# Optimization experiments

Measured on AMD Instinct MI355X. Metric: run time of the kernel, lower is better.

The kernel has to match this reference:

```python
import math
import jax, jax.numpy as jnp
from jax import lax

D_MODEL = 1024
BATCH = 16
SEQ = 4096
DEPTH = 1

HEAD_DIM = 64
D_MIX = D_MODEL
A_HEADS = D_MIX // 2 // HEAD_DIM
A_KV = A_HEADS // 4
B_HEADS = D_MIX // 2 // HEAD_DIM
B_KV = B_HEADS // 4
D_A = A_HEADS * HEAD_DIM
D_B = B_HEADS * HEAD_DIM
KV_A = A_KV * HEAD_DIM
KV_B = B_KV * HEAD_DIM
N_HEADS_TOTAL = A_HEADS + B_HEADS
SWA_WINDOW = 128
ATTN_BLOCK = 128
CMP_LEN = 32
CMP_STRIDE = 16
CMP_HIDDEN = 256
SEL_LEN = 64
SEL_TOPK = 16
NSA_WINDOW = 512
NSA_Q_CHUNK = 32
N_NSA_BRANCHES = 3
N_BUCKETS = 32
MAX_DISTANCE = 128
FORCE_BONUS = 1e4
EPS = 1e-6
PROJ_SIZES = (D_A, KV_A, KV_A, D_A,
              D_B, KV_B, KV_B, KV_B, KV_B, KV_B, KV_B, D_B, B_HEADS * N_NSA_BRANCHES)
D_PROJ = sum(PROJ_SIZES)


def _split_points():
    pts, acc = [], 0
    for s in PROJ_SIZES[:-1]:
        acc += s
        pts.append(acc)
    return pts


def rms_norm(x, gain):
    xf = x.astype(jnp.float32)
    y = xf * lax.rsqrt(jnp.mean(xf * xf, -1, keepdims=True) + EPS)
    return (y * gain.astype(jnp.float32)).astype(x.dtype)


def qk_norm(t, gain):
    tf = t.astype(jnp.float32)
    return tf * lax.rsqrt(jnp.mean(tf * tf, -1, keepdims=True) + EPS) * gain.astype(jnp.float32)


def t5_bucket(dist):
    n = jnp.maximum(dist, 0)
    max_exact = N_BUCKETS // 2
    nf = jnp.maximum(n, 1).astype(jnp.float32)
    large = max_exact + (jnp.log(nf / max_exact) / math.log(MAX_DISTANCE / max_exact)
                         * (N_BUCKETS - max_exact)).astype(jnp.int32)
    large = jnp.minimum(large, N_BUCKETS - 1)
    return jnp.where(n < max_exact, n, large)


def masked_softmax(logits, mask, sink=None):
    z = jnp.where(mask, logits, -jnp.inf)
    m = jnp.max(z, -1, keepdims=True)
    if sink is not None:
        m = jnp.maximum(m, sink)
    m = jnp.where(jnp.isfinite(m), m, 0.0)
    e = jnp.where(mask, jnp.exp(z - m), 0.0)
    denom = jnp.sum(e, -1, keepdims=True)
    if sink is not None:
        denom = denom + jnp.exp(sink - m)
    return e / jnp.maximum(denom, 1e-30)


def banded_gqa(q, k, v, window, head_bias, sinks):
    Bn, S, H, D = q.shape
    G = k.shape[2]
    R = H // G
    nblk = S // ATTN_BLOCK
    span = window + ATTN_BLOCK
    kp = jnp.pad(k.astype(jnp.float32), ((0, 0), (window, 0), (0, 0), (0, 0)))
    vp = jnp.pad(v.astype(jnp.float32), ((0, 0), (window, 0), (0, 0), (0, 0)))
    qb = q.reshape(Bn, nblk, ATTN_BLOCK, G, R, D).transpose(1, 0, 2, 3, 4, 5)
    hb = head_bias.astype(jnp.float32)
    sink = None if sinks is None else sinks.astype(jnp.float32).reshape(G, R, 1, 1)
    q_off = jnp.arange(ATTN_BLOCK)
    k_off = jnp.arange(span)

    def block(args):
        qi, i = args
        start = i * ATTN_BLOCK
        kb = lax.dynamic_slice_in_dim(kp, start, span, axis=1)
        vb = lax.dynamic_slice_in_dim(vp, start, span, axis=1)
        t = start + q_off
        s = start - window + k_off
        dist = t[:, None] - s[None, :]
        mask = (dist >= 0) & (dist < window) & (s[None, :] >= 0)
        bias = hb[t5_bucket(dist)].reshape(ATTN_BLOCK, span, G, R).transpose(2, 3, 0, 1)
        logits = jnp.einsum('btgrd,bsgd->bgrts', qi, kb) + bias
        p = masked_softmax(logits, mask, sink)
        return jnp.einsum('bgrts,bsgd->btgrd', p, vb)

    out = lax.map(block, (qb, jnp.arange(nblk)))
    return out.transpose(1, 0, 2, 3, 4, 5).reshape(Bn, S, H, D)


def compress_blocks(t, pos, w1, w2):
    Bn, S, G, D = t.shape
    nc = (S - CMP_LEN) // CMP_STRIDE + 1
    idx = jnp.arange(nc)[:, None] * CMP_STRIDE + jnp.arange(CMP_LEN)[None, :]
    blocks = t[:, idx] + pos[None, None, :, None, :]
    flat = blocks.transpose(0, 1, 3, 2, 4).reshape(Bn, nc, G, CMP_LEN * D)
    return jax.nn.silu(flat @ w1) @ w2


def nsa_cmp_sel(q, k_cmp, v_cmp, k_sel, v_sel, head_bias):
    Bn, S, H, D = q.shape
    G = k_sel.shape[2]
    R = H // G
    nc = k_cmp.shape[1]
    ns = S // SEL_LEN
    topk = min(SEL_TOPK, ns)
    qc_len = NSA_Q_CHUNK
    nch = S // qc_len
    kc = k_cmp.astype(jnp.float32)
    vc = v_cmp.astype(jnp.float32)
    ks_b = k_sel.astype(jnp.float32).reshape(Bn, ns, SEL_LEN, G, D).transpose(0, 3, 1, 2, 4)
    vs_b = v_sel.astype(jnp.float32).reshape(Bn, ns, SEL_LEN, G, D).transpose(0, 3, 1, 2, 4)
    c_lo = jnp.arange(nc) * CMP_STRIDE
    c_end = c_lo + CMP_LEN - 1
    s_lo = jnp.arange(ns) * SEL_LEN
    overlap = jnp.clip(jnp.minimum(c_lo[:, None] + CMP_LEN, s_lo[None, :] + SEL_LEN)
                       - jnp.maximum(c_lo[:, None], s_lo[None, :]), 0, None).astype(jnp.float32) / CMP_LEN
    tbl = head_bias.astype(jnp.float32).reshape(N_BUCKETS, G, R).transpose(1, 0, 2)
    g_idx = jnp.arange(G)[None, :, None, None]
    blk = jnp.arange(ns)
    gather = jax.vmap(jax.vmap(lambda kb, ix: kb[ix]))
    qch = q.reshape(Bn, nch, qc_len, G, R, D).transpose(1, 0, 2, 3, 4, 5)

    def chunk(args):
        qi, i = args
        t = i * qc_len + jnp.arange(qc_len)
        logits_c = jnp.einsum('btgrd,bngd->bgrtn', qi, kc)
        p_c = masked_softmax(logits_c, c_end[None, :] <= t[:, None])
        o_cmp = jnp.einsum('bgrtn,bngd->btgrd', p_c, vc)
        imp = jnp.einsum('bgrtn,nj->bgtj', p_c, overlap)
        cur = t // SEL_LEN
        valid = blk[None, :] <= cur[:, None]
        forced = (blk[None, :] == 0) | (blk[None, :] == cur[:, None]) | (blk[None, :] == cur[:, None] - 1)
        score = jnp.where(valid, imp + jnp.where(forced, FORCE_BONUS, 0.0), -jnp.inf)
        _, sel = lax.top_k(score, topk)
        kg = gather(ks_b, sel).reshape(Bn, G, qc_len, topk * SEL_LEN, D)
        vg = gather(vs_b, sel).reshape(Bn, G, qc_len, topk * SEL_LEN, D)
        spos = (sel[..., None] * SEL_LEN + jnp.arange(SEL_LEN)).reshape(Bn, G, qc_len, topk * SEL_LEN)
        dist = t[None, None, :, None] - spos
        bias = tbl[g_idx, t5_bucket(dist)].transpose(0, 1, 4, 2, 3)
        logits_s = jnp.einsum('btgrd,bgtld->bgrtl', qi, kg) + bias
        p_s = masked_softmax(logits_s, (dist >= 0)[:, :, None])
        o_sel = jnp.einsum('bgrtl,bgtld->btgrd', p_s, vg)
        return o_cmp, o_sel

    o_cmp, o_sel = lax.map(chunk, (qch, jnp.arange(nch)))
    o_cmp = o_cmp.transpose(1, 0, 2, 3, 4, 5).reshape(Bn, S, H, D)
    o_sel = o_sel.transpose(1, 0, 2, 3, 4, 5).reshape(Bn, S, H, D)
    return o_cmp, o_sel


def hybrid_layer(x, c, w_ada, b_ada, norm_gain, w_in, b_nsa_gate, q_gain_a, k_gain_a, sinks,
                 q_gain_b, k_gain_cmp, k_gain_sel, k_gain_win, cmp_pos_k, cmp_pos_v,
                 w_cmp_k1, w_cmp_k2, w_cmp_v1, w_cmp_v2, w_out, rel_bias):
    Bn, S, _ = x.shape
    qscale = HEAD_DIM ** -0.5
    mod = jax.nn.silu(c) @ w_ada + b_ada
    shift, scale, gate = jnp.split(mod, 3, axis=-1)
    h = rms_norm(x, norm_gain) * (1 + scale[:, None, :]) + shift[:, None, :]
    proj = h @ w_in
    (q_a, k_a, v_a, z_a, q_b, kc, vc, ks, vs, kw, vw, z_b, g_b) = jnp.split(proj, _split_points(), axis=-1)
    heads = lambda t, n: t.reshape(Bn, S, n, HEAD_DIM)

    qa = qk_norm(heads(q_a, A_HEADS), q_gain_a) * qscale
    ka = qk_norm(heads(k_a, A_KV), k_gain_a)
    o_a = banded_gqa(qa, ka, heads(v_a, A_KV), SWA_WINDOW, rel_bias[:, :A_HEADS], sinks)

    bias_b = rel_bias[:, A_HEADS:]
    qb = qk_norm(heads(q_b, B_HEADS), q_gain_b) * qscale
    k_cmp = qk_norm(compress_blocks(heads(kc, B_KV), cmp_pos_k, w_cmp_k1, w_cmp_k2), k_gain_cmp)
    v_cmp = compress_blocks(heads(vc, B_KV), cmp_pos_v, w_cmp_v1, w_cmp_v2)
    k_sel = qk_norm(heads(ks, B_KV), k_gain_sel)
    k_win = qk_norm(heads(kw, B_KV), k_gain_win)
    o_cmp, o_sel = nsa_cmp_sel(qb, k_cmp, v_cmp, k_sel, heads(vs, B_KV), bias_b)
    o_win = banded_gqa(qb, k_win, heads(vw, B_KV), NSA_WINDOW, bias_b, None)
    gb = jax.nn.sigmoid((g_b + b_nsa_gate).astype(jnp.float32)).reshape(Bn, S, B_HEADS, N_NSA_BRANCHES, 1)
    o_b = gb[..., 0, :] * o_cmp + gb[..., 1, :] * o_sel + gb[..., 2, :] * o_win

    y = jnp.concatenate([o_a.reshape(Bn, S, D_A) * jax.nn.silu(z_a.astype(jnp.float32)),
                         o_b.reshape(Bn, S, D_B) * jax.nn.silu(z_b.astype(jnp.float32))], axis=-1)
    out = y.astype(x.dtype) @ w_out
    return x + gate[:, None, :] * out


def setup_inputs(seed: int = 0) -> dict:
    key = jax.random.key(seed)
    ks = jax.random.split(key, 24)
    nrm = lambda k, shape, s: jax.random.normal(k, shape, jnp.float32) * s
    gain = lambda k, shape: 1.0 + 0.1 * jax.random.normal(k, shape, jnp.float32)
    L = DEPTH
    return {
        "x": nrm(ks[0], (BATCH, SEQ, D_MODEL), 1.0),
        "c": nrm(ks[1], (BATCH, D_MODEL), 1.0),
        "w_ada": nrm(ks[2], (L, D_MODEL, 3 * D_MODEL), 0.5 * D_MODEL ** -0.5),
        "b_ada": nrm(ks[3], (L, 3 * D_MODEL), 0.01),
        "norm_gain": gain(ks[4], (L, D_MODEL)),
        "w_in": nrm(ks[5], (L, D_MODEL, D_PROJ), D_MODEL ** -0.5),
        "b_nsa_gate": nrm(ks[6], (L, B_HEADS * N_NSA_BRANCHES), 0.1),
        "q_gain_a": gain(ks[7], (L, HEAD_DIM)),
        "k_gain_a": gain(ks[8], (L, HEAD_DIM)),
        "sinks": nrm(ks[9], (L, A_HEADS), 1.0),
        "q_gain_b": gain(ks[10], (L, HEAD_DIM)),
        "k_gain_cmp": gain(ks[11], (L, HEAD_DIM)),
        "k_gain_sel": gain(ks[12], (L, HEAD_DIM)),
        "k_gain_win": gain(ks[13], (L, HEAD_DIM)),
        "cmp_pos_k": nrm(ks[14], (L, CMP_LEN, HEAD_DIM), 0.5),
        "cmp_pos_v": nrm(ks[15], (L, CMP_LEN, HEAD_DIM), 0.5),
        "w_cmp_k1": nrm(ks[16], (L, CMP_LEN * HEAD_DIM, CMP_HIDDEN), (CMP_LEN * HEAD_DIM) ** -0.5),
        "w_cmp_k2": nrm(ks[17], (L, CMP_HIDDEN, HEAD_DIM), CMP_HIDDEN ** -0.5),
        "w_cmp_v1": nrm(ks[18], (L, CMP_LEN * HEAD_DIM, CMP_HIDDEN), (CMP_LEN * HEAD_DIM) ** -0.5),
        "w_cmp_v2": nrm(ks[19], (L, CMP_HIDDEN, HEAD_DIM), CMP_HIDDEN ** -0.5),
        "w_out": nrm(ks[20], (L, D_MIX, D_MODEL), D_MIX ** -0.5),
        "rel_bias": nrm(ks[21], (N_BUCKETS, N_HEADS_TOTAL), 0.5),
    }


def reference(x, c, w_ada, b_ada, norm_gain, w_in, b_nsa_gate, q_gain_a, k_gain_a, sinks,
              q_gain_b, k_gain_cmp, k_gain_sel, k_gain_win, cmp_pos_k, cmp_pos_v,
              w_cmp_k1, w_cmp_k2, w_cmp_v1, w_cmp_v2, w_out, rel_bias):
    for l in range(DEPTH):
        x = hybrid_layer(x, c, w_ada[l], b_ada[l], norm_gain[l], w_in[l], b_nsa_gate[l],
                         q_gain_a[l], k_gain_a[l], sinks[l], q_gain_b[l], k_gain_cmp[l],
                         k_gain_sel[l], k_gain_win[l], cmp_pos_k[l], cmp_pos_v[l],
                         w_cmp_k1[l], w_cmp_k2[l], w_cmp_v1[l], w_cmp_v2[l], w_out[l], rel_bias)
    return x
```

## Files before the change

### kernel.hip

```cpp
#include <hip/hip_runtime.h>
#include <cstdio>
#include <cstdint>

#ifndef GEMM_ALIGN
#define GEMM_ALIGN true
#endif
#ifndef GEMM_SP2
#define GEMM_SP2 true
#endif
#ifndef N_LAUNCHES
#define N_LAUNCHES 1
#endif

#define DI __device__ __forceinline__
#define LAS __attribute__((address_space(3)))
typedef unsigned short bf16_t;
typedef short bf16x8 __attribute__((ext_vector_type(8)));
typedef short s16x4 __attribute__((ext_vector_type(4)));
typedef float f32x2 __attribute__((ext_vector_type(2)));
typedef float f32x4 __attribute__((ext_vector_type(4)));
typedef float f32x16 __attribute__((ext_vector_type(16)));
typedef unsigned u32x2 __attribute__((ext_vector_type(2)));
typedef unsigned u32x4 __attribute__((ext_vector_type(4)));
typedef __bf16 bf16x2v __attribute__((ext_vector_type(2)));
// ... 457 lines not shown
        const int tid = tid_, lane = tid & 63, w = tid >> 6, tok = lane & 15, kq = lane >> 4;
        const int b = rt >> 4;
        const float* shift = mod + b * 3072; const float* scale = shift + 1024;
        __syncthreads();
        for (int k = tid; k < 1024; k += NTHREADS) { AB[k] = p.norm_gain[k] * (1.f + scale[k]); AB[1024 + k] = shift[k]; }
        __syncthreads();
        { const int c = tid & 31, kc = tid >> 5; float av = 0.f;
#pragma unroll 8
          for (int it = 0; it < 64; ++it) { const int k = kc + 16 * it; const float wr = c < 24 ? p.w_in[(size_t)k * NPROJ + 3072 + c] : 0.f;
              av += AB[1024 + k] * wr;
              if (c < L1_WGROWS) *(bf16_t*)(lds + L1_WG + c * L1_WGS + k * 2) = (bf16_t)(pk2(wr * AB[k], 0.f) & 0xffffu); }
          ((float*)(lds + L1_ACC))[kc * 32 + c] = av; }
        __syncthreads();
        if (tid < 32) { float a = 0.f; for (int kc = 0; kc < 16; ++kc) a += ((const float*)(lds + L1_ACC))[kc * 32 + tid]; VB[tid] = a + (tid < 24 ? p.b_gate[tid] : 0.f); }
        __syncthreads();
        const float* xb = p.x + ((size_t)rt * 256 + tok) * 1024 + 128 * w + 8 * kq;
        const char* wgA = lds + L1_WG + tok * L1_WGS + (128 * w + 8 * kq) * 2;
        const char* wgB = lds + L1_WG + (tok < 8 ? 16 + tok : 24) * L1_WGS + (128 * w + 8 * kq) * 2;
        f32x4 xsa[2][4][2], xsb[2][4][2];
#pragma unroll
        for (int r = 0; r < 2; ++r)
#pragma unroll
            for (int s = 0; s < 4; ++s) { xsa[r][s][0] = *(const f32x4*)(xb + r * 16 * 1024 + 32 * s); xsa[r][s][1] = *(const f32x4*)(xb + r * 16 * 1024 + 32 * s + 4); }
        auto step = [&](f32x4 (&xv)[2][4][2], f32x4 (&xl)[2][4][2], const int g) {
            if (g + 1 < 8) { const float* xg = xb + (size_t)(g + 1) * 32 * 1024;
#pragma unroll
                for (int r = 0; r < 2; ++r)
#pragma unroll
                    for (int s = 0; s < 4; ++s) { xl[r][s][0] = *(const f32x4*)(xg + r * 16 * 1024 + 32 * s); xl[r][s][1] = *(const f32x4*)(xg + r * 16 * 1024 + 32 * s + 4); } }
            float* SS = (float*)(lds + L1_SS + (g & 1) * 1024); float* ACC = (float*)(lds + L1_ACC + (g & 1) * L1_ACCB);
            float ss[2] = {0.f, 0.f}; f32x4 a0[2], a1[2];
#pragma unroll
            for (int r = 0; r < 2; ++r) { a0[r] = (f32x4){0.f, 0.f, 0.f, 0.f}; a1[r] = (f32x4){0.f, 0.f, 0.f, 0.f}; }
#pragma unroll
            for (int s = 0; s < 4; ++s) {
                const bf16x8 wf0 = *(const bf16x8*)(wgA + 64 * s), wf1 = *(const bf16x8*)(wgB + 64 * s);
#pragma unroll
                for (int r = 0; r < 2; ++r) {
                    const f32x4 u = xv[r][s][0], v = xv[r][s][1];
                    ss[r] += (u.x * u.x + u.y * u.y) + (u.z * u.z + u.w * u.w) + (v.x * v.x + v.y * v.y) + (v.z * v.z + v.w * v.w);
                    u32x4 pb; pb.x = pk2(u.x, u.y); pb.y = pk2(u.z, u.w); pb.z = pk2(v.x, v.y); pb.w = pk2(v.z, v.w);
                    const bf16x8 xf = __builtin_bit_cast(bf16x8, pb);
                    a0[r] = mfma16(wf0, xf, a0[r]); a1[r] = mfma16(wf1, xf, a1[r]);
                }
            }
#pragma unroll
            for (int r = 0; r < 2; ++r) {
                float t = ss[r]; t += __shfl_xor(t, 16); t += __shfl_xor(t, 32);
                if (kq == 0) SS[r * 128 + w * 16 + tok] = t;
                float* ar = ACC + (r * 128 + w * 16 + tok) * L1_ACCS + 4 * kq;
                *(f32x4*)ar = a0[r]; *(f32x4*)(ar + 16) = a1[r];
            }
            __syncthreads();
            float rstd[2];
#pragma unroll
            for (int r = 0; r < 2; ++r) { float t = 0.f;
#pragma unroll
                for (int ww = 0; ww < 8; ++ww) t += SS[r * 128 + ww * 16 + tok];
                rstd[r] = rsq(t * (1.f / 1024.f) + EPS); }
            bf16_t* hrow = H + ((size_t)rt * 256 + g * 32 + tok) * 1024 + 128 * w + 8 * kq;
#pragma unroll
            for (int s = 0; s < 4; ++s) { const int k = 128 * w + 32 * s + 8 * kq;
                const f32x4 g0 = *(const f32x4*)(AB + k), g1 = *(const f32x4*)(AB + k + 4), s0 = *(const f32x4*)(AB + 1024 + k), s1 = *(const f32x4*)(AB + 1024 + k + 4);
#pragma unroll
                for (int r = 0; r < 2; ++r) {
                    const f32x4 h0 = xv[r][s][0] * rstd[r] * g0 + s0, h1 = xv[r][s][1] * rstd[r] * g1 + s1;
                    u32x4 o; o.x = pk2(h0.x, h0.y); o.y = pk2(h0.z, h0.w); o.z = pk2(h1.x, h1.y); o.w = pk2(h1.z, h1.w);
                    *(u32x4*)(hrow + r * 16 * 1024 + 32 * s) = o; } }
            { const int t32 = tid >> 4, cp = tid & 15;
              const float* SSr = SS + (t32 >> 4) * 128 + (t32 & 15); const float* ACr = ACC + ((t32 >> 4) * 128 + (t32 & 15)) * L1_ACCS + cp;
              float t = 0.f, v0 = 0.f, v1 = 0.f;
#pragma unroll
              for (int ww = 0; ww < 8; ++ww) { t += SSr[ww * 16]; v0 += ACr[ww * 16 * L1_ACCS]; v1 += ACr[ww * 16 * L1_ACCS + 16]; }
              const float rs = rsq(t * (1.f / 1024.f) + EPS);
              float* gp = GB + ((size_t)rt * 256 + g * 32 + t32) * 24 + cp;
              gp[0] = sigm(rs * v0 + VB[cp]);
              if (cp < 8) gp[16] = sigm(rs * v1 + VB[16 + cp]); }
        };
#pragma unroll 1
        for (int g = 0; g < 8; g += 2) { step(xsa, xsb, g); step(xsb, xsa, g + 1); }
    }
}

DI void p3_item(const Params& p, int item, char* lds, int tid) {
    const int lane = tid & 63, w = tid >> 6;
    const int kv = item & 1, ct = (item >> 1) & 7, bg = item >> 4, b = bg >> 1, g = bg & 1;
    const bf16_t* HM = (const bf16_t*)(p.ws + WS_HM);
    const int slot = (kv ? 30 : 28) + g;
    const bf16_t* Xbase = HM + ((size_t)slot * M + (size_t)b * 4096) * 64;
    const bf16_t* W1 = (const bf16_t*)(p.ws + WS_W1T) + (size_t)kv * 256 * 2048;
    const bf16_t* W2 = (const bf16_t*)(p.ws + WS_W2T) + (size_t)kv * 64 * 256;
    const float* bias1 = (const float*)(p.ws + WS_BIAS1) + kv * 256;
    const int srow = tid >> 3, sch = tid & 7;
    const int sofs = srow * 128 + ((sch ^ ((srow >> 1) & 7)) << 4);
    int cx = ct * 32 + srow; if (cx > 254) cx = 254;
    const bf16_t* xp = Xbase + (size_t)cx * 1024 + sch * 8;
    const bf16_t* wp = W1 + (size_t)srow * 2048 + sch * 8;
    constexpr int STG = 36864;
    u32x4 wrA[8], wrB[8], xrA, xrB;
    f32x4 acc[4][2];
#pragma unroll
    for (int i = 0; i < 4; ++i) { acc[i][0] = (f32x4){0.f, 0.f, 0.f, 0.f}; acc[i][1] = (f32x4){0.f, 0.f, 0.f, 0.f}; }
#define P3_LOAD(WR, XR, KT) do { _Pragma("unroll") for (int q = 0; q < 8; ++q) WR[q] = *(const u32x4*)(wp + (size_t)q * 32 * 2048 + (KT) * 64); XR = *(const u32x4*)(xp + (KT) * 64); } while (0)
#define P3_STORE(WR, XR, BUF) do { char* d_ = lds + (BUF) * STG; _Pragma("unroll") for (int q = 0; q < 8; ++q) *(u32x4*)(d_ + sofs + q * 4096) = WR[q]; *(u32x4*)(d_ + 32768 + sofs) = XR; } while (0)
#define P3_COMPUTE(BUF) do { const char* sW = lds + (BUF) * STG; const char* sX = sW + 32768; \
        _Pragma("unroll") for (int ks = 0; ks < 2; ++ks) { const int co = ((ks * 4 + fq) ^ fsw) << 4; bf16x8 wf[4], xf[2]; \
            _Pragma("unroll") for (int i = 0; i < 4; ++i) wf[i] = *(const bf16x8*)(sW + (w * 64 + i * 16) * 128 + fro + co); \
            _Pragma("unroll") for (int i = 0; i < 2; ++i) xf[i] = *(const bf16x8*)(sX + (i * 16) * 128 + fro + co); \
            _Pragma("unroll") for (int ni = 0; ni < 4; ++ni) _Pragma("unroll") for (int mi = 0; mi < 2; ++mi) acc[ni][mi] = mfma16(wf[ni], xf[mi], acc[ni][mi]); } } while (0)
    const int fro = (lane & 15) * 128, fsw = (lane >> 1) & 7, fq = lane >> 4;
    P3_LOAD(wrA, xrA, 0); P3_LOAD(wrB, xrB, 1);
    P3_STORE(wrA, xrA, 0);
    __syncthreads();
    for (int kt = 0; kt < 32; kt += 2) {
        if (kt + 2 < 32) P3_LOAD(wrA, xrA, kt + 2);
        P3_COMPUTE(0);
        P3_STORE(wrB, xrB, 1);
        __syncthreads();
        if (kt + 3 < 32) P3_LOAD(wrB, xrB, kt + 3);
        P3_COMPUTE(1);
        if (kt + 2 < 32) P3_STORE(wrA, xrA, 0);
        __syncthreads();
    }
#undef P3_LOAD
#undef P3_STORE
#undef P3_COMPUTE
    char* Hs = lds;
    float* Os = (float*)(lds + 16384);
    {
        const int dq = (lane >> 4) * 4;
#pragma unroll
        for (int ni = 0; ni < 4; ++ni) { const int n = w * 64 + ni * 16 + dq; const f32x4 bv = *(const f32x4*)(bias1 + n);
#pragma unroll
            for (int mi = 0; mi < 2; ++mi) { const int m = mi * 16 + (lane & 15); const f32x4 a = acc[ni][mi] + bv;
                u32x2 o; o.x = pk2(a.x * sigm(a.x), a.y * sigm(a.y)); o.y = pk2(a.z * sigm(a.z), a.w * sigm(a.w));
                *(u32x2*)(Hs + m * 512 + (((n >> 3) ^ (m & 15)) << 4) + ((n >> 2) & 1) * 8) = o; } }
    }
    __syncthreads();
    {
        f32x4 a2[2] = {(f32x4){0.f, 0.f, 0.f, 0.f}, (f32x4){0.f, 0.f, 0.f, 0.f}};
        const bf16_t* w2p = W2 + (size_t)(w * 16 + (lane & 15)) * 256 + fq * 8;
#pragma unroll
        for (int ks = 0; ks < 8; ++ks) {
            const bf16x8 wf = *(const bf16x8*)(w2p + ks * 32);
#pragma unroll
            for (int mi = 0; mi < 2; ++mi) { const int m = mi * 16 + (lane & 15);
                const bf16x8 xf = *(const bf16x8*)(Hs + m * 512 + (((ks * 4 + fq) ^ (m & 15)) << 4));
                a2[mi] = mfma16(wf, xf, a2[mi]); }
        }
#pragma unroll
        for (int mi = 0; mi < 2; ++mi) *(f32x4*)(Os + (mi * 16 + (lane & 15)) * 68 + w * 16 + fq * 4) = a2[mi];
    }
    __syncthreads();
    {
        const int m = tid >> 3, d0 = (tid & 7) * 8;
        f32x4 v0 = *(const f32x4*)(Os + m * 68 + d0), v1 = *(const f32x4*)(Os + m * 68 + d0 + 4);
        if (kv == 0) {
            float ss = (v0.x * v0.x + v0.y * v0.y) + (v0.z * v0.z + v0.w * v0.w) + (v1.x * v1.x + v1.y * v1.y) + (v1.z * v1.z + v1.w * v1.w);
            ss += __shfl_xor(ss, 1); ss += __shfl_xor(ss, 2); ss += __shfl_xor(ss, 4);
            const float rs = rsq(ss * (1.f / 64.f) + EPS);
            v0 = v0 * rs * *(const f32x4*)(p.k_gain_cmp + d0); v1 = v1 * rs * *(const f32x4*)(p.k_gain_cmp + d0 + 4);
        }
        u32x4 o; o.x = pk2(v0.x, v0.y); o.y = pk2(v0.z, v0.w); o.z = pk2(v1.x, v1.y); o.w = pk2(v1.z, v1.w);
        *(u32x4*)((bf16_t*)(p.ws + (kv ? WS_VCMP : WS_KCMP)) + ((size_t)bg * 256 + ct * 32 + m) * 64 + d0) = o;
    }
    __syncthreads();
}
DI void phase3(const Params& p, char* lds) {
    const int half = threadIdx.x >> 8, ht = threadIdx.x & 255;
    for (int it = blockIdx.x; it < 256; it += gridDim.x) p3_item(p, 2 * it + half, lds + half * 73728, ht);
}

constexpr int L4_WSCR = 65536;
constexpr int L4_TBL0 = L4_WSCR + 8 * 8448;
constexpr int L4_TBL1 = L4_TBL0 + 7424;
constexpr int L4_SC = L4_TBL1 + 7424;
constexpr int L4_UNIT = L4_SC + 64;
static_assert(L4_UNIT + 16 <= LDS_MISC, "P4 LDS map");
struct WB { int hi_min, hi_max, lo_min, lo_max; };

template <int OFF> DI s16x4 tr_read(unsigned a) { s16x4 r; asm volatile("ds_read_b64_tr_b16 %0, %1 offset:%2" : "=&v"(r) : "v"(a), "i"(OFF) : "memory"); return r; }
#define TR_WAIT() do { asm volatile("s_waitcnt lgkmcnt(0)" ::: "memory"); __builtin_amdgcn_sched_barrier(0); } while (0)
#define PK8(L, H) (bf16x8){L[0], L[1], L[2], L[3], H[0], H[1], H[2], H[3]}
struct LaneC { int kA, vA0, vA1, Xc, h4; };
DI void pack_p(const f32x16& s, float& lsum, bf16x8 (&pf)[2]) {
    float e[16];
#pragma unroll
    for (int r = 0; r < 16; ++r) e[r] = ex2(s[r]);
    float t0 = (e[0] + e[1]) + (e[2] + e[3]), t1 = (e[4] + e[5]) + (e[6] + e[7]), t2 = (e[8] + e[9]) + (e[10] + e[11]), t3 = (e[12] + e[13]) + (e[14] + e[15]);
    lsum += (t0 + t1) + (t2 + t3);
#pragma unroll
    for (int s2 = 0; s2 < 2; ++s2) { u32x4 pp; pp.x = pk2(e[8 * s2 + 0], e[8 * s2 + 1]); pp.y = pk2(e[8 * s2 + 2], e[8 * s2 + 3]);
        pp.z = pk2(e[8 * s2 + 4], e[8 * s2 + 5]); pp.w = pk2(e[8 * s2 + 6], e[8 * s2 + 7]); pf[s2] = __builtin_bit_cast(bf16x8, pp); }
}
DI void subtile2_pv(const char* lds, int stoff  , int k0, const LaneC& lc, const bf16x8 (&qa)[4], const bf16x8 (&qb)[4],
                    f32x16 (&OA)[2], f32x16 (&OB)[2], float& lA, float& lB,
                    const f32x16& cin  , float tadd  , bool use_tbl, int tboffA, int tboffB,
                    bool need_hi, int hi_t, bool need_lo, int lo_t) {
    f32x16 sa, sb;
    bf16x8 kf[4];
#pragma unroll
    for (int ks = 0; ks < 4; ++ks) kf[ks] = *(const bf16x8*)(lds + stoff + (lc.kA ^ (ks << 5)));
    sa = cin; sb = cin;
    __builtin_amdgcn_s_setprio(1);
#pragma unroll
    for (int ks = 0; ks < 4; ++ks) sa = mfma32(kf[ks], qa[ks], sa);
#pragma unroll
    for (int ks = 0; ks < 4; ++ks) sb = mfma32(kf[ks], qb[ks], sb);
    __builtin_amdgcn_s_setprio(0);
    if (use_tbl) {
        const int X = lc.Xc + k0; const int to = (X & 1) * 928 + (X & ~1) * 4; const char* tpa = lds + tboffA + to; const char* tpb = lds + tboffB + to;
#pragma unroll
        for (int q = 0; q < 4; ++q) { const f32x2 t0 = *(const f32x2*)(tpa + 32 * q), t1 = *(const f32x2*)(tpa + 32 * q + 8);
            sa[4 * q] += t0.x + tadd; sa[4 * q + 1] += t0.y + tadd; sa[4 * q + 2] += t1.x + tadd; sa[4 * q + 3] += t1.y + tadd;
            const f32x2 u0 = *(const f32x2*)(tpb + 32 * q), u1 = *(const f32x2*)(tpb + 32 * q + 8);
            sb[4 * q] += u0.x + tadd; sb[4 * q + 1] += u0.y + tadd; sb[4 * q + 2] += u1.x + tadd; sb[4 * q + 3] += u1.y + tadd; }
    }
    if (need_hi) { const int H = hi_t - k0 - lc.h4;
#pragma unroll
        for (int r = 0; r < 16; ++r) { const bool ok = (r & 3) + 8 * (r >> 2) <= H; sa[r] = ok ? sa[r] : -INFINITY; sb[r] = ok ? sb[r] : -INFINITY; } }
    if (need_lo) { const int L = lo_t - k0 - lc.h4;
#pragma unroll
        for (int r = 0; r < 16; ++r) { const bool ok = (r & 3) + 8 * (r >> 2) >= L; sa[r] = ok ? sa[r] : -INFINITY; sb[r] = ok ? sb[r] : -INFINITY; } }
    const unsigned vb = (unsigned)(size_t)(LAS const char*)lds + (unsigned)(stoff + 8192);
    const unsigned va0 = vb + (unsigned)lc.vA0, va1 = vb + (unsigned)lc.vA1;
    const s16x4 a0 = tr_read<0>(va0), a1 = tr_read<1024>(va0), a2 = tr_read<2048>(va0), a3 = tr_read<3072>(va0);
    const s16x4 b0 = tr_read<0>(va1), b1 = tr_read<1024>(va1), b2 = tr_read<2048>(va1), b3 = tr_read<3072>(va1);
    bf16x8 pa[2], pb[2];
    pack_p(sa, lA, pa);
    TR_WAIT();
    __builtin_amdgcn_s_setprio(1);
    OA[0] = mfma32(PK8(a0, a1), pa[0], OA[0]); OA[1] = mfma32(PK8(b0, b1), pa[0], OA[1]);
    OA[0] = mfma32(PK8(a2, a3), pa[1], OA[0]); OA[1] = mfma32(PK8(b2, b3), pa[1], OA[1]);
    __builtin_amdgcn_s_setprio(0);
    __builtin_amdgcn_sched_barrier(0);
    pack_p(sb, lB, pb);
    __builtin_amdgcn_sched_barrier(0);
    __builtin_amdgcn_s_setprio(1);
    OB[0] = mfma32(PK8(a0, a1), pb[0], OB[0]); OB[1] = mfma32(PK8(b0, b1), pb[0], OB[1]);
    OB[0] = mfma32(PK8(a2, a3), pb[1], OB[0]); OB[1] = mfma32(PK8(b2, b3), pb[1], OB[1]);
    __builtin_amdgcn_s_setprio(0);
}

DI void load_q(const bf16_t* HM, int slot, int m, int lane, bf16x8 (&qf)[4]) {
    const bf16_t* q = HM + ((size_t)slot * M + m) * 64 + (lane >> 5) * 8;
#pragma unroll
    for (int ks = 0; ks < 4; ++ks) qf[ks] = *(const bf16x8*)(q + ks * 16);
}
DI void write_y2(bf16_t* Y, const bf16_t* HM, int zslotA, int zslotB, int m, int colA, int colB, int lane, const f32x16 (&ya)[2], const f32x16 (&yb)[2]) {
    const int h = lane >> 5;
    const bf16_t* za = HM + ((size_t)zslotA * M + m) * 64 + 4 * h; const bf16_t* zb = HM + ((size_t)zslotB * M + m) * 64 + 4 * h;
    u32x2 zza[8], zzb[8];
#pragma unroll
    for (int i = 0; i < 8; ++i) { zza[i] = *(const u32x2*)(za + 8 * i); zzb[i] = *(const u32x2*)(zb + 8 * i); }
    asm volatile("" ::: "memory");
    bf16_t* ypa = Y + (size_t)m * 1024 + colA + 4 * h; bf16_t* ypb = Y + (size_t)m * 1024 + colB + 4 * h;
#pragma unroll
    for (int i = 0; i < 8; ++i) { const int db = i >> 2, rg = i & 3;
        u32x2 o; o.x = pk2(ya[db][4 * rg + 0] * bflo(zza[i].x), ya[db][4 * rg + 1] * bfhi(zza[i].x));
        o.y = pk2(ya[db][4 * rg + 2] * bflo(zza[i].y), ya[db][4 * rg + 3] * bfhi(zza[i].y));
        *(u32x2*)(ypa + 8 * i) = o;
        u32x2 q; q.x = pk2(yb[db][4 * rg + 0] * bflo(zzb[i].x), yb[db][4 * rg + 1] * bfhi(zzb[i].x));
        q.y = pk2(yb[db][4 * rg + 2] * bflo(zzb[i].y), yb[db][4 * rg + 3] * bfhi(zzb[i].y));
        *(u32x2*)(ypb + 8 * i) = q; }
}
DI float table_far(const float* tbl, int r) { return tbl[r * 464 + 63]; }
DI f32x16 cmp_qk(const char* lds, int st, int lane, const bf16x8 (&qf)[4]) {
    f32x16 s;
#pragma unroll
    for (int i = 0; i < 16; ++i) s[i] = 0.f;
    const int row = st * 32 + (lane & 31), h = lane >> 5; const char* kp = lds + row * 128; const int sw = (row >> 1) & 7;
#pragma unroll
    for (int ks = 0; ks < 4; ++ks) { const bf16x8 kf = *(const bf16x8*)(kp + (((2 * ks + h) ^ sw) << 4)); s = mfma32(kf, qf[ks], s); }
    return s;
}

DI void unit(const Params& p, bool isB, int bg, int qb, char* lds) {
    int tid_ = threadIdx.x; asm volatile("" : "+v"(tid_));
    const int tid = tid_, lane = tid & 63, w = __builtin_amdgcn_readfirstlane(tid >> 6), b = bg >> 1, g = bg & 1, h = lane >> 5;
    const bf16_t* HM = (const bf16_t*)(p.ws + WS_HM); bf16_t* Y = (bf16_t*)(p.ws + WS_Y); const float* GB = (const float*)(p.ws + WS_GB);
    float* tbl0 = (float*)(lds + L4_TBL0); float* tbl1 = (float*)(lds + L4_TBL1); float* sc = (float*)(lds + L4_SC);
    float* wsc = (float*)(lds + L4_WSCR + w * 8448) + lane;
    const int t0 = isB ? qb * 256 : qb * 128, tq0 = t0 + 32 * (isB ? w : (w & 3)), tq = tq0 + (lane & 31), m = b * 4096 + tq;
    const int thi = (t0 + (isB ? 255 : 127)) >> 6;
    const bf16_t* Kc = (const bf16_t*)(p.ws + WS_KCMP) + (size_t)bg * 256 * 64;
    const bf16_t* Vc = (const bf16_t*)(p.ws + WS_VCMP) + (size_t)bg * 256 * 64;
    const int hic_t = (tq - 31) >> 4;
    const int ctmax = ((t0 + 224) >> 4) >> 6;
    const float* TG = (const float*)(p.ws + WS_TBL);
    const float ccmp = TG[3 * 8 * 464 + 24];
    unsigned mask_even = 0xffffffffu, mask_odd = 0xffffffffu;
// ... 58 lines not shown
            mask_even = 1u; mask_odd = 0u;
            if (cur & 1) { mask_odd |= 1u << (cur >> 1); mask_even |= 1u << ((cur - 1) >> 1); }
            else { mask_even |= 1u << (cur >> 1); mask_odd |= 1u << ((cur - 1) >> 1); }
#pragma unroll 1
            for (int it = 0; it < 13; ++it) {
                unsigned mx = 0u;
#pragma unroll 8
                for (int i = 0; i < 32; ++i) { const unsigned k = keyL[i * 64]; mx = mx > k ? mx : k; }
                const unsigned mo = (unsigned)__shfl_xor((int)mx, 32); mx = mx > mo ? mx : mo;
                const int j = 63 - (int)(mx & 63u);
                if ((j & 1) == h) keyL[(j >> 1) * 64] = 0u;
                if (j & 1) mask_odd |= 1u << (j >> 1); else mask_even |= 1u << (j >> 1);
            }
        }
    }
    __syncthreads();
    const int nbr = isB ? 3 : 1;
    int lo0, hi0, lo1 = 0, hi1 = 0, lo2 = 0, hi2 = 0;
    const bf16_t *Kb0, *Vb0, *Kb1 = nullptr, *Vb1 = nullptr, *Kb2 = nullptr, *Vb2 = nullptr;
    if (!isB) { lo0 = (t0 - 128) < 0 ? 0 : ((t0 - 128) >> 6); hi0 = thi;
        Kb0 = HM + ((size_t)(8 + g) * M + (size_t)b * 4096) * 64; Vb0 = HM + ((size_t)(10 + g) * M + (size_t)b * 4096) * 64; }
    else { lo0 = 0; hi0 = ctmax; lo1 = 0; hi1 = thi; lo2 = (t0 - 512) < 0 ? 0 : ((t0 - 512) >> 6); hi2 = thi;
        Kb0 = Kc; Vb0 = Vc;
        Kb1 = HM + ((size_t)(32 + g) * M + (size_t)b * 4096) * 64; Vb1 = HM + ((size_t)(34 + g) * M + (size_t)b * 4096) * 64;
        Kb2 = HM + ((size_t)(36 + g) * M + (size_t)b * 4096) * 64; Vb2 = HM + ((size_t)(38 + g) * M + (size_t)b * 4096) * 64; }
    int l_it = 0, l_br = 0, l_tile = lo0, k_issued = 0, kidx = 0;
    const int n_it = isB ? 2 * nbr : 1;
    const int drow = 8 * w + (lane >> 3), dpc = lane & 7;
    const int koff = drow * 64 + ((dpc ^ ((drow >> 1) & 7)) << 3);
    const int voff = drow * 64 + ((dpc ^ (((drow >> 1) & 1) << 2)) << 3);
    LaneC lc;
    { const int kr = lane & 31, i16 = lane & 15, q4 = i16 >> 2, p4 = i16 & 3, g16 = (lane >> 4) & 1, vsw = ((q4 >> 1) & 1) << 3, cb = 4 * g16 + p4;
      lc.kA = kr * 128 + ((h ^ ((kr >> 1) & 7)) << 4);
      lc.vA0 = (4 * h + q4) * 128 + ((cb ^ vsw) << 3); lc.vA1 = (4 * h + q4) * 128 + (((8 + cb) ^ vsw) << 3);
      lc.Xc = 191 - tq + 4 * h; lc.h4 = 4 * h; }
#define ISSUE_INTERVAL() do { if (l_it < n_it) { \
        const bf16_t* kb_ = l_br == 0 ? Kb0 : (l_br == 1 ? Kb1 : Kb2); const bf16_t* vb_ = l_br == 0 ? Vb0 : (l_br == 1 ? Vb1 : Vb2); \
        const int lhi_ = l_br == 0 ? hi0 : (l_br == 1 ? hi1 : hi2); \
        LAS unsigned* dst_ = (LAS unsigned*)(lds + (k_issued & 1) * 32768 + w * 1024); \
        __builtin_amdgcn_global_load_lds((const unsigned*)(kb_ + (size_t)l_tile * 4096 + koff), dst_, 16, 0, 0); \
        __builtin_amdgcn_global_load_lds((const unsigned*)(vb_ + (size_t)l_tile * 4096 + voff), dst_ + 2048, 16, 0, 0); \
        if (l_tile < lhi_) { \
            __builtin_amdgcn_global_load_lds((const unsigned*)(kb_ + (size_t)(l_tile + 1) * 4096 + koff), dst_ + 4096, 16, 0, 0); \
            __builtin_amdgcn_global_load_lds((const unsigned*)(vb_ + (size_t)(l_tile + 1) * 4096 + voff), dst_ + 6144, 16, 0, 0); } \
        l_tile += 2; \
        if (l_tile > lhi_) { ++l_it; l_br = (l_br + 1 == nbr) ? 0 : l_br + 1; l_tile = l_br == 0 ? lo0 : (l_br == 1 ? lo1 : lo2); } } \
        ++k_issued; } while (0)
    ISSUE_INTERVAL();
    bf16x8 qfa[4], qfb[4];
    unsigned* wpk = (unsigned*)wsc;
#pragma unroll 1
    for (int it = 0; it < n_it; ++it) {
        const int hp = isB ? it / 3 : (w >> 2), br = isB ? it - 3 * hp : 0, rA = 2 * hp, rB = 2 * hp + 1;
        const int mode = isB ? br + 1 : 0;
        if (br == 0) { load_q(HM, (isB ? 20 : 0) + 4 * g + rA, m, lane, qfa); load_q(HM, (isB ? 20 : 0) + 4 * g + rB, m, lane, qfb); }
        const int tlo = __builtin_amdgcn_readfirstlane(br == 0 ? lo0 : (br == 1 ? lo1 : lo2)), th = __builtin_amdgcn_readfirstlane(br == 0 ? hi0 : (br == 1 ? hi1 : hi2));
        int hi_t = tq, lo_t = 0; bool bias = true, sel = false, scaled = true;
        int tboffA = L4_TBL0 + rA * 1856, tboffB = L4_TBL0 + rB * 1856; WB wb; wb.hi_min = tq0; wb.hi_max = tq0 + 31; wb.lo_min = 0; wb.lo_max = 0;
        float gateA = 1.f, gateB = 1.f, ccom = 0.f, fA = 1.f, fB = 1.f;
        if (mode == 0) { lo_t = tq - 127; wb.lo_min = tq0 - 127; wb.lo_max = tq0 + 31 - 127; }
        else if (mode == 1) { hi_t = hic_t; bias = false; wb.hi_min = (tq0 - 31) >> 4; wb.hi_max = tq0 >> 4; ccom = ccmp; }
        else if (mode == 2) { sel = true; scaled = false; ccom = TG[3 * 8 * 464 + 25 + 1]; fA = ex2(table_far(tbl0, rA) - ccom); fB = ex2(table_far(tbl0, rB) - ccom); }
        else { tboffA = L4_TBL1 + rA * 1856; tboffB = L4_TBL1 + rB * 1856; scaled = false; ccom = TG[3 * 8 * 464 + 25 + 2];
            fA = ex2(table_far(tbl1, rA) - ccom); fB = ex2(table_far(tbl1, rB) - ccom);
            lo_t = tq - 511; wb.lo_min = tq0 - 511; wb.lo_max = tq0 + 31 - 511; }
        if (isB) { gateA = GB[(size_t)m * 24 + (4 * g + rA) * 3 + br]; gateB = GB[(size_t)m * 24 + (4 * g + rB) * 3 + br]; }
        f32x16 OA[2], OB[2], cin;
#pragma unroll
        for (int i = 0; i < 16; ++i) { OA[0][i] = 0.f; OA[1][i] = 0.f; OB[0][i] = 0.f; OB[1][i] = 0.f; cin[i] = ccom; }
        float lA = 0.f, lB = 0.f;
#pragma unroll 1
        for (int tile0 = tlo; tile0 <= th; tile0 += 2) {
            asm volatile("s_waitcnt vmcnt(0)" ::: "memory");
            __builtin_amdgcn_s_barrier();
            asm volatile("" ::: "memory");
            ISSUE_INTERVAL();
            const int sbase = (kidx & 1) * 32768;
            ++kidx;
#pragma unroll 1
            for (int tt = 0; tt < 2; ++tt) {
                const int tile = tile0 + tt;
                if (tile > th) break;
                const int stoff = sbase + tt * 16384;
                bool any = true;
                if (sel) { const unsigned mk = (tile & 1) ? mask_odd : mask_even; const bool bit = (mk >> (tile >> 1)) & 1u;
                    any = __ballot(bit) != 0ull;
                    if (any) { const float cv = bit ? ccom : -INFINITY;
#pragma unroll
                        for (int i = 0; i < 16; ++i) cin[i] = cv; } }
                if (any) {
#pragma unroll
                    for (int sub = 0; sub < 2; ++sub) {
                        const int k0 = tile * 64 + sub * 32;
                        if (k0 > wb.hi_max || k0 + 31 < wb.lo_min) continue;
                        const bool need_hi = k0 + 31 > wb.hi_min, need_lo = k0 < wb.lo_max;
                        const bool use_tbl = bias && (tq0 - (k0 + 31) < 128);
                        if (use_tbl && !scaled) {
                            scaled = true;
#pragma unroll
                            for (int i = 0; i < 16; ++i) { OA[0][i] *= fA; OA[1][i] *= fA; OB[0][i] *= fB; OB[1][i] *= fB; }
                            lA *= fA; lB *= fB; }
                        subtile2_pv(lds, stoff + sub * 4096, k0, lc, qfa, qfb, OA, OB, lA, lB, cin, -ccom, use_tbl, tboffA, tboffB, need_hi, hi_t, need_lo, lo_t);
                    }
                }
            }
        }
        if (!scaled) { lA *= fA; lB *= fB;
#pragma unroll
            for (int i = 0; i < 16; ++i) { OA[0][i] *= fA; OA[1][i] *= fA; OB[0][i] *= fB; OB[1][i] *= fB; } }
        float la = lA + __shfl_xor(lA, 32), lb = lB + __shfl_xor(lB, 32);
        if (mode == 0) { la += ex2((p.sinks[4 * g + rA] - sc[rA]) * LOG2E); lb += ex2((p.sinks[4 * g + rB] - sc[rB]) * LOG2E); }
        const float sa_ = (la > 0.f ? 1.f / la : 0.f) * gateA, sb_ = (lb > 0.f ? 1.f / lb : 0.f) * gateB;
#pragma unroll
        for (int i = 0; i < 16; ++i) { OA[0][i] *= sa_; OA[1][i] *= sa_; OB[0][i] *= sb_; OB[1][i] *= sb_; }
        if (br != 0) {
#pragma unroll
            for (int i = 0; i < 8; ++i) { const unsigned u0 = wpk[i * 64], u1 = wpk[(8 + i) * 64], v0 = wpk[(16 + i) * 64], v1 = wpk[(24 + i) * 64];
                OA[0][2 * i] += bflo(u0); OA[0][2 * i + 1] += bfhi(u0); OA[1][2 * i] += bflo(u1); OA[1][2 * i + 1] += bfhi(u1);
                OB[0][2 * i] += bflo(v0); OB[0][2 * i + 1] += bfhi(v0); OB[1][2 * i] += bflo(v1); OB[1][2 * i + 1] += bfhi(v1); }
        }
        if (br == nbr - 1) {
            write_y2(Y, HM, (isB ? 40 : 12) + 4 * g + rA, (isB ? 40 : 12) + 4 * g + rB, m, (isB ? 512 : 0) + (4 * g + rA) * 64, (isB ? 512 : 0) + (4 * g + rB) * 64, lane, OA, OB);
        } else {
#pragma unroll
            for (int i = 0; i < 8; ++i) { wpk[i * 64] = pk2(OA[0][2 * i], OA[0][2 * i + 1]); wpk[(8 + i) * 64] = pk2(OA[1][2 * i], OA[1][2 * i + 1]);
                wpk[(16 + i) * 64] = pk2(OB[0][2 * i], OB[0][2 * i + 1]); wpk[(24 + i) * 64] = pk2(OB[1][2 * i], OB[1][2 * i + 1]); }
        }
    }
#undef ISSUE_INTERVAL
    asm volatile("s_waitcnt vmcnt(0)" ::: "memory");
    __syncthreads();
}

DI void phase4(const Params& p, char* lds) {
    unsigned* ctr = (unsigned*)(p.ws + WS_CTL);
    volatile int* su = (volatile int*)(lds + L4_UNIT);
    for (;;) {
        if (threadIdx.x == 0) *su = (int)atomicAdd(ctr, 1u);
        __syncthreads();
        const int u = __builtin_amdgcn_readfirstlane(*su);
        __syncthreads();
        if (u >= 1536) break;
        const bool isB = u < 512; const int uu = isB ? u : u - 512;
        unit(p, isB, uu & 31, (isB ? 15 : 31) - (uu >> 5), lds);
    }
}

__global__ void __launch_bounds__(NTHREADS, 2) fwd_kernel(Params p) {
    extern __shared__ __attribute__((aligned(16))) char lds[];
    const int lo = p.ph_lo, hi = p.ph_hi;
    volatile LAS unsigned* misc = (volatile LAS unsigned*)(LAS char*)(lds + LDS_MISC);
    if (threadIdx.x < 16) misc[threadIdx.x] = 0u;
    __syncthreads();
    XcdBarrier bar = xcd_barrier_post((unsigned*)(p.ws + WS_CTL) + 1024, misc);
#define IN(k) (lo <= (k) && (k) < hi)
#define SEAM(k) do { if (IN((k) + 1)) xcd_barrier(bar); } while (0)
    if (IN(0)) { phase0(p, lds); SEAM(0); }
    if (IN(1)) { phase1(p, lds); SEAM(1); }
    if (IN(2)) {
        pg8::Gemm gm{(const bf16_t*)(p.ws + WS_H), (const bf16_t*)(p.ws + WS_WINT), M, NPADW, 1024};
        pg8::StaticOrder S; S.init(M, NPADW, (int)gridDim.x, (int)blockIdx.x);
        EpiIn E{(bf16_t*)(p.ws + WS_HM), (float*)(p.ws + WS_GB), p.q_gain_a, p.k_gain_a, p.q_gain_b, p.k_gain_sel, p.k_gain_win, p.b_gate};
        pg8::gemm_phase<EpiIn, pg8::StaticOrder, GEMM_ALIGN, GEMM_SP2>((LAS unsigned char*)lds, gm, S, E);
        SEAM(2);
    }
    if (IN(3)) { phase3(p, lds); SEAM(3); }
    if (IN(4)) { phase4(p, lds); SEAM(4); }
    if (IN(5)) {
        pg8::Gemm gm{(const bf16_t*)(p.ws + WS_Y), (const bf16_t*)(p.ws + WS_WOUTT), M, 1024, 1024};
        pg8::StaticOrder S; S.init(M, 1024, (int)gridDim.x, (int)blockIdx.x);
        EpiOut E{p.x, (const float*)(p.ws + WS_MOD), p.out};
        pg8::gemm_phase<EpiOut, pg8::StaticOrder, GEMM_ALIGN, GEMM_SP2>((LAS unsigned char*)lds, gm, S, E);
    }
#undef IN
#undef SEAM
}

extern "C" void kernel_launch(void* const* d_in, const int* in_sizes, int n_in, void* d_out, int out_size, void* d_ws, size_t ws_size, hipStream_t stream) {
    static int grid = 0;
    if (grid == 0) {
        if (n_in != 22 || out_size != M * DM || ws_size < WS_END) { fprintf(stderr, "kernel_launch: unexpected shapes (n_in %d out %d ws %zu need %zu)\n", n_in, out_size, ws_size, (size_t)WS_END); grid = -1; return; }
        int dev = 0, cus = 0, per_cu = 0;
        (void)hipGetDevice(&dev); (void)hipDeviceGetAttribute(&cus, hipDeviceAttributeMultiprocessorCount, dev);
        (void)hipFuncSetAttribute((const void*)fwd_kernel, hipFuncAttributeMaxDynamicSharedMemorySize, LDS_BYTES);
        (void)hipOccupancyMaxActiveBlocksPerMultiprocessor(&per_cu, (const void*)fwd_kernel, NTHREADS, LDS_BYTES);
// ... 20 lines not shown
```

Baseline: 1.364 ms.

## Share W1 tile across paired compression items and interleave score MFMAs

Phase 3 now runs two compression items (adjacent chunk tiles) per 512-thread block, sharing one staged W1 tile in LDS instead of each half loading its own copy. This halves per-thread W1 global loads and register staging. In the attention subtile, the table-bias path starts scores from zero with a selection term passed separately, and the QK MFMAs for the two heads are interleaved. The risk is that both halves must now synchronise on shared buffers and the LDS layout changes.

```diff
diff --git a/kernel.hip b/kernel.hip
--- a/kernel.hip
+++ b/kernel.hip
@@ -563,9 +563,9 @@
     }
 }
 
-DI void p3_item(const Params& p, int item, char* lds, int tid) {
-    const int lane = tid & 63, w = tid >> 6;
-    const int kv = item & 1, ct = (item >> 1) & 7, bg = item >> 4, b = bg >> 1, g = bg & 1;
+DI void p3_pair(const Params& p, int it, char* lds, int tid) {
+    const int lane = tid & 63, wv = tid >> 6, half = wv >> 2, w = wv & 3, ht = tid & 255;
+    const int kv = it & 1, combo = 2 * (it >> 1) + half, ct = combo & 7, bg = combo >> 3, b = bg >> 1, g = bg & 1;
     const bf16_t* HM = (const bf16_t*)(p.ws + WS_HM);
     const int slot = (kv ? 30 : 28) + g;
     const bf16_t* Xbase = HM + ((size_t)slot * M + (size_t)b * 4096) * 64;
@@ -574,17 +574,19 @@
     const float* bias1 = (const float*)(p.ws + WS_BIAS1) + kv * 256;
     const int srow = tid >> 3, sch = tid & 7;
     const int sofs = srow * 128 + ((sch ^ ((srow >> 1) & 7)) << 4);
-    int cx = ct * 32 + srow; if (cx > 254) cx = 254;
+    const int xrow = ht >> 3;
+    const int xofs = xrow * 128 + ((sch ^ ((xrow >> 1) & 7)) << 4);
+    int cx = ct * 32 + xrow; if (cx > 254) cx = 254;
     const bf16_t* xp = Xbase + (size_t)cx * 1024 + sch * 8;
     const bf16_t* wp = W1 + (size_t)srow * 2048 + sch * 8;
-    constexpr int STG = 36864;
-    u32x4 wrA[8], wrB[8], xrA, xrB;
+    constexpr int STG = 40960;
+    u32x4 wrA[4], wrB[4], xrA, xrB;
     f32x4 acc[4][2];
 #pragma unroll
     for (int i = 0; i < 4; ++i) { acc[i][0] = (f32x4){0.f, 0.f, 0.f, 0.f}; acc[i][1] = (f32x4){0.f, 0.f, 0.f, 0.f}; }
-#define P3_LOAD(WR, XR, KT) do { _Pragma("unroll") for (int q = 0; q < 8; ++q) WR[q] = *(const u32x4*)(wp + (size_t)q * 32 * 2048 + (KT) * 64); XR = *(const u32x4*)(xp + (KT) * 64); } while (0)
-#define P3_STORE(WR, XR, BUF) do { char* d_ = lds + (BUF) * STG; _Pragma("unroll") for (int q = 0; q < 8; ++q) *(u32x4*)(d_ + sofs + q * 4096) = WR[q]; *(u32x4*)(d_ + 32768 + sofs) = XR; } while (0)
-#define P3_COMPUTE(BUF) do { const char* sW = lds + (BUF) * STG; const char* sX = sW + 32768; \
+#define P3_LOAD(WR, XR, KT) do { _Pragma("unroll") for (int q = 0; q < 4; ++q) WR[q] = *(const u32x4*)(wp + (size_t)q * 64 * 2048 + (KT) * 64); XR = *(const u32x4*)(xp + (KT) * 64); } while (0)
+#define P3_STORE(WR, XR, BUF) do { char* d_ = lds + (BUF) * STG; _Pragma("unroll") for (int q = 0; q < 4; ++q) *(u32x4*)(d_ + sofs + q * 8192) = WR[q]; *(u32x4*)(d_ + 32768 + half * 4096 + xofs) = XR; } while (0)
+#define P3_COMPUTE(BUF) do { const char* sW = lds + (BUF) * STG; const char* sX = sW + 32768 + half * 4096; \
         _Pragma("unroll") for (int ks = 0; ks < 2; ++ks) { const int co = ((ks * 4 + fq) ^ fsw) << 4; bf16x8 wf[4], xf[2]; \
             _Pragma("unroll") for (int i = 0; i < 4; ++i) wf[i] = *(const bf16x8*)(sW + (w * 64 + i * 16) * 128 + fro + co); \
             _Pragma("unroll") for (int i = 0; i < 2; ++i) xf[i] = *(const bf16x8*)(sX + (i * 16) * 128 + fro + co); \
@@ -606,8 +608,9 @@
 #undef P3_LOAD
 #undef P3_STORE
 #undef P3_COMPUTE
-    char* Hs = lds;
-    float* Os = (float*)(lds + 16384);
+    char* hb = lds + half * 40960;
+    char* Hs = hb;
+    float* Os = (float*)(hb + 16384);
     {
         const int dq = (lane >> 4) * 4;
 #pragma unroll
@@ -634,7 +637,7 @@
     }
     __syncthreads();
     {
-        const int m = tid >> 3, d0 = (tid & 7) * 8;
+        const int m = ht >> 3, d0 = (ht & 7) * 8;
         f32x4 v0 = *(const f32x4*)(Os + m * 68 + d0), v1 = *(const f32x4*)(Os + m * 68 + d0 + 4);
         if (kv == 0) {
             float ss = (v0.x * v0.x + v0.y * v0.y) + (v0.z * v0.z + v0.w * v0.w) + (v1.x * v1.x + v1.y * v1.y) + (v1.z * v1.z + v1.w * v1.w);
@@ -648,8 +651,7 @@
     __syncthreads();
 }
 DI void phase3(const Params& p, char* lds) {
-    const int half = threadIdx.x >> 8, ht = threadIdx.x & 255;
-    for (int it = blockIdx.x; it < 256; it += gridDim.x) p3_item(p, 2 * it + half, lds + half * 73728, ht);
+    for (int it = blockIdx.x; it < 256; it += gridDim.x) p3_pair(p, it, lds, threadIdx.x);
 }
 
 constexpr int L4_WSCR = 65536;
@@ -682,12 +684,13 @@
     bf16x8 kf[4];
 #pragma unroll
     for (int ks = 0; ks < 4; ++ks) kf[ks] = *(const bf16x8*)(lds + stoff + (lc.kA ^ (ks << 5)));
-    sa = cin; sb = cin;
+    if (use_tbl) {
+#pragma unroll
+        for (int i = 0; i < 16; ++i) { sa[i] = 0.f; sb[i] = 0.f; }
+    } else { sa = cin; sb = cin; }
     __builtin_amdgcn_s_setprio(1);
 #pragma unroll
-    for (int ks = 0; ks < 4; ++ks) sa = mfma32(kf[ks], qa[ks], sa);
-#pragma unroll
-    for (int ks = 0; ks < 4; ++ks) sb = mfma32(kf[ks], qb[ks], sb);
+    for (int ks = 0; ks < 4; ++ks) { sa = mfma32(kf[ks], qa[ks], sa); sb = mfma32(kf[ks], qb[ks], sb); }
     __builtin_amdgcn_s_setprio(0);
     if (use_tbl) {
         const int X = lc.Xc + k0; const int to = (X & 1) * 928 + (X & ~1) * 4; const char* tpa = lds + tboffA + to; const char* tpb = lds + tboffB + to;
@@ -912,9 +915,9 @@
                 const int tile = tile0 + tt;
                 if (tile > th) break;
                 const int stoff = sbase + tt * 16384;
-                bool any = true;
+                float selterm = 0.f; bool any = true;
                 if (sel) { const unsigned mk = (tile & 1) ? mask_odd : mask_even; const bool bit = (mk >> (tile >> 1)) & 1u;
-                    any = __ballot(bit) != 0ull;
+                    selterm = bit ? 0.f : -INFINITY; any = __ballot(bit) != 0ull;
                     if (any) { const float cv = bit ? ccom : -INFINITY;
 #pragma unroll
                         for (int i = 0; i < 16; ++i) cin[i] = cv; } }
@@ -930,7 +933,7 @@
 #pragma unroll
                             for (int i = 0; i < 16; ++i) { OA[0][i] *= fA; OA[1][i] *= fA; OB[0][i] *= fB; OB[1][i] *= fB; }
                             lA *= fA; lB *= fB; }
-                        subtile2_pv(lds, stoff + sub * 4096, k0, lc, qfa, qfb, OA, OB, lA, lB, cin, -ccom, use_tbl, tboffA, tboffB, need_hi, hi_t, need_lo, lo_t);
+                        subtile2_pv(lds, stoff + sub * 4096, k0, lc, qfa, qfb, OA, OB, lA, lB, cin, selterm, use_tbl, tboffA, tboffB, need_hi, hi_t, need_lo, lo_t);
                     }
                 }
             }
```

Measured after the change: 1.356 ms. Within noise of the previous version (-0.6%).
